# Performance work log

Measured on AMD Instinct MI355X. Metric: run time of the kernel, lower is better.

Reference implementation:

```python
"""One layer of a conditioned hybrid decoder trunk.

Layer l (sandwich norm + adaLN modulation from per-sequence vector c):
  mod = silu(c) @ W_ada + b_ada -> (shift1, scale1, gate1, shift2, scale2, gate2)
  h   = RMSNorm_pre(x) * (1 + scale1) + shift1
  [q_lat | kv_lat | k_rope | z | xBC | dt | gate_a | gate_b] = h @ W_in   (one combined projection)
  A   = MLA(q_lat, kv_lat, k_rope) @ W_oA          (multi-head latent attention, causal)
  Bo  = Mamba2_SSD(z, xBC, dt) @ W_oB              (grouped-head SSD, causal conv, chunked scan)
  mix = (sigmoid(gate_a) * A + sigmoid(gate_b) * Bo) @ W_out
  x   = x + gate1 * RMSNorm_post(mix)
  h2  = RMSNorm_pre2(x) * (1 + scale2) + shift2
  x   = x + gate2 * RMSNorm_post2(relu(h2 @ W1)^2 @ W2)

Inputs: x (BATCH, SEQ, D_MODEL) f32, c (BATCH, D_MODEL) f32, positions (BATCH, SEQ) int32,
plus per-layer parameters stacked on a leading DEPTH axis.
Output: (BATCH, SEQ, D_MODEL).
"""
import jax, jax.numpy as jnp
from jax import lax
import numpy as np

D_MODEL = 1024
BATCH = 16
SEQ = 4096
DEPTH = 1

MLA_HEADS = 8
QK_NOPE_DIM = 128
QK_ROPE_DIM = 64
V_HEAD_DIM = 128
Q_LORA_RANK = 256
KV_LORA_RANK = 256
ROPE_THETA = 10000.0
Q_BLOCK = 128
SSM_D_INNER = 2 * D_MODEL
SSM_HEAD_DIM = 64
SSM_HEADS = SSM_D_INNER // SSM_HEAD_DIM
SSM_GROUPS = 8
SSM_HEADS_PER_GROUP = SSM_HEADS // SSM_GROUPS
SSM_STATE = 128
CONV_WIDTH = 4
SSD_CHUNK = 128
CONV_CH = SSM_D_INNER + 2 * SSM_GROUPS * SSM_STATE
D_FF = 4 * D_MODEL
EPS = 1e-6
IN_SIZES = (Q_LORA_RANK, KV_LORA_RANK, QK_ROPE_DIM, SSM_D_INNER, CONV_CH, SSM_HEADS, D_MODEL, D_MODEL)
IN_COLS = Q_LORA_RANK + KV_LORA_RANK + QK_ROPE_DIM + SSM_D_INNER + CONV_CH + SSM_HEADS + 2 * D_MODEL


def rms_norm(x, g):
    xf = x.astype(jnp.float32)
    y = xf * lax.rsqrt(jnp.mean(xf * xf, axis=-1, keepdims=True) + EPS)
    return (y * g.astype(jnp.float32)).astype(x.dtype)


def split_cols(t, sizes):
    idx = [int(v) for v in np.cumsum(sizes)[:-1]]
    return jnp.split(t, idx, axis=-1)


def rope_tables(positions):
    half = QK_ROPE_DIM // 2
    inv = ROPE_THETA ** (-jnp.arange(half, dtype=jnp.float32) / half)
    ang = positions.astype(jnp.float32)[..., None] * inv
    return jnp.cos(ang), jnp.sin(ang)


def apply_rope(t, cos, sin):
    half = QK_ROPE_DIM // 2
    t1, t2 = t[..., :half], t[..., half:]
    return jnp.concatenate([t1 * cos - t2 * sin, t1 * sin + t2 * cos], axis=-1).astype(t.dtype)


def mla_attention(q_lat, kv_lat, k_rope, positions, g_q, g_kv, w_uq, w_ukv):
    """Causal MLA: low-rank compressed q and kv, decoupled shared rotary key."""
    B, S, _ = q_lat.shape
    q = (rms_norm(q_lat, g_q) @ w_uq).reshape(B, S, MLA_HEADS, QK_NOPE_DIM + QK_ROPE_DIM)
    q_nope, q_rope = q[..., :QK_NOPE_DIM], q[..., QK_NOPE_DIM:]
    kv = (rms_norm(kv_lat, g_kv) @ w_ukv).reshape(B, S, MLA_HEADS, QK_NOPE_DIM + V_HEAD_DIM)
    k_nope, v = kv[..., :QK_NOPE_DIM], kv[..., QK_NOPE_DIM:]
    cos, sin = rope_tables(positions)
    q_rope = apply_rope(q_rope, cos[:, :, None, :], sin[:, :, None, :])
    k_rope = apply_rope(k_rope, cos, sin)
    scale = (QK_NOPE_DIM + QK_ROPE_DIM) ** -0.5
    outs = []
    for i in range(S // Q_BLOCK):
        q0, q1 = i * Q_BLOCK, (i + 1) * Q_BLOCK
        s = (jnp.einsum('bqhd,bkhd->bhqk', q_nope[:, q0:q1], k_nope[:, :q1]).astype(jnp.float32)
             + jnp.einsum('bqhr,bkr->bhqk', q_rope[:, q0:q1], k_rope[:, :q1]).astype(jnp.float32)) * scale
        causal = jnp.arange(q1)[None, :] <= jnp.arange(q0, q1)[:, None]
        p = jax.nn.softmax(jnp.where(causal, s, -jnp.inf), axis=-1).astype(v.dtype)
        outs.append(jnp.einsum('bhqk,bkhd->bqhd', p, v[:, :q1]))
    return jnp.concatenate(outs, axis=1).reshape(B, S, MLA_HEADS * V_HEAD_DIM)


def causal_depthwise_conv(u, w, b):
    S = u.shape[1]
    up = jnp.pad(u, ((0, 0), (CONV_WIDTH - 1, 0), (0, 0)))
    out = b
    for k in range(CONV_WIDTH):
        out = out + up[:, k:k + S] * w[k]
    return out


def ssd_chunked(xh, dt, A, Bm, Cm):
    """Mamba-2 SSD, chunked form, zero initial state.
    xh (B,S,G,Hg,P), dt (B,S,G,Hg) f32, A (G,Hg) f32 negative, Bm/Cm (B,S,G,N)."""
    Bsz, S, G, Hg, P = xh.shape
    N = Bm.shape[-1]
    L = SSD_CHUNK
    nc = S // L
    xdt = (xh * dt[..., None]).reshape(Bsz, nc, L, G, Hg, P)
    a_cum = jnp.cumsum((dt * A).reshape(Bsz, nc, L, G, Hg), axis=2)
    Bc = Bm.reshape(Bsz, nc, L, G, N).astype(jnp.float32)
    Cc = Cm.reshape(Bsz, nc, L, G, N).astype(jnp.float32)
    seg = a_cum[:, :, :, None] - a_cum[:, :, None, :]
    tri = jnp.tril(jnp.ones((L, L), dtype=bool))[:, :, None, None]
    decay = jnp.exp(jnp.where(tri, seg, -jnp.inf))
    cb = jnp.einsum('bclgn,bcsgn->bclsg', Cc, Bc)
    y_diag = jnp.einsum('bclsg,bclsgh,bcsghp->bclghp', cb, decay, xdt)
    decay_to_end = jnp.exp(a_cum[:, :, -1:] - a_cum)
    states = jnp.einsum('bclgn,bclgh,bclghp->bcghpn', Bc, decay_to_end, xdt)
    chunk_decay = jnp.exp(a_cum[:, :, -1])

    def step(h, inp):
        s_c, d_c = inp
        return h * d_c[..., None, None] + s_c, h

    h0 = jnp.zeros((Bsz, G, Hg, P, N), dtype=states.dtype)
    _, h_prev = lax.scan(step, h0, (jnp.moveaxis(states, 1, 0), jnp.moveaxis(chunk_decay, 1, 0)))
    h_prev = jnp.moveaxis(h_prev, 0, 1)
    y_off = jnp.einsum('bclgn,bcghpn,bclgh->bclghp', Cc, h_prev, jnp.exp(a_cum))
    return (y_diag + y_off).reshape(Bsz, S, G, Hg, P)


def mamba2_mixer(z, xbc, dt_raw, conv_w, conv_b, dt_bias, a_log, d_skip, g_ssm_out):
    B, S, _ = z.shape
    xbc = jax.nn.silu(causal_depthwise_conv(xbc, conv_w, conv_b))
    xs, Bm, Cm = split_cols(xbc, (SSM_D_INNER, SSM_GROUPS * SSM_STATE, SSM_GROUPS * SSM_STATE))
    xh = xs.reshape(B, S, SSM_GROUPS, SSM_HEADS_PER_GROUP, SSM_HEAD_DIM)
    Bm = Bm.reshape(B, S, SSM_GROUPS, SSM_STATE)
    Cm = Cm.reshape(B, S, SSM_GROUPS, SSM_STATE)
    dt = jax.nn.softplus(dt_raw.astype(jnp.float32).reshape(B, S, SSM_GROUPS, SSM_HEADS_PER_GROUP)
                         + dt_bias.astype(jnp.float32).reshape(SSM_GROUPS, SSM_HEADS_PER_GROUP))
    A = -jnp.exp(a_log.astype(jnp.float32)).reshape(SSM_GROUPS, SSM_HEADS_PER_GROUP)
    y = ssd_chunked(xh, dt, A, Bm, Cm)
    y = y + d_skip.reshape(SSM_GROUPS, SSM_HEADS_PER_GROUP)[:, :, None] * xh
    y = y.reshape(B, S, SSM_D_INNER).astype(z.dtype)
    yg = (y * jax.nn.silu(z)).reshape(B, S, SSM_GROUPS, SSM_D_INNER // SSM_GROUPS)
    yg = rms_norm(yg, g_ssm_out.reshape(SSM_GROUPS, SSM_D_INNER // SSM_GROUPS))
    return yg.reshape(B, S, SSM_D_INNER)


def setup_inputs(seed: int = 0) -> dict:
    key = jax.random.key(seed)
    ks = jax.random.split(key, 32)
    f32 = jnp.float32

    def nrm(k, shape, scale):
        return jax.random.normal(k, shape, f32) * scale

    def gain(k, shape):
        return 1.0 + 0.05 * jax.random.normal(k, shape, f32)

    Ld = DEPTH
    x = jax.random.normal(ks[0], (BATCH, SEQ, D_MODEL), f32)
    c = jax.random.normal(ks[1], (BATCH, D_MODEL), f32)
    offs = jax.random.randint(ks[2], (BATCH, 1), 0, 2048, dtype=jnp.int32)
    positions = (offs + jnp.arange(SEQ, dtype=jnp.int32)[None, :]).astype(jnp.int32)
    dt0 = jnp.exp(jax.random.uniform(ks[16], (Ld, SSM_HEADS), f32, np.log(1e-3), np.log(1e-1)))
    return {
        "x": x,
        "c": c,
        "positions": positions,
        "w_ada": nrm(ks[3], (Ld, D_MODEL, 6 * D_MODEL), 0.5 * D_MODEL ** -0.5),
        "b_ada": nrm(ks[4], (Ld, 6 * D_MODEL), 0.01),
        "g_pre_mix": gain(ks[5], (Ld, D_MODEL)),
        "g_post_mix": gain(ks[6], (Ld, D_MODEL)),
        "w_in": nrm(ks[7], (Ld, D_MODEL, IN_COLS), D_MODEL ** -0.5),
        "g_q_lat": gain(ks[8], (Ld, Q_LORA_RANK)),
        "g_kv_lat": gain(ks[9], (Ld, KV_LORA_RANK)),
        "w_uq": nrm(ks[10], (Ld, Q_LORA_RANK, MLA_HEADS * (QK_NOPE_DIM + QK_ROPE_DIM)), Q_LORA_RANK ** -0.5),
        "w_ukv": nrm(ks[11], (Ld, KV_LORA_RANK, MLA_HEADS * (QK_NOPE_DIM + V_HEAD_DIM)), KV_LORA_RANK ** -0.5),
        "w_o_attn": nrm(ks[12], (Ld, MLA_HEADS * V_HEAD_DIM, D_MODEL), (MLA_HEADS * V_HEAD_DIM) ** -0.5),
        "conv_w": nrm(ks[13], (Ld, CONV_WIDTH, CONV_CH), CONV_WIDTH ** -0.5),
        "conv_b": nrm(ks[14], (Ld, CONV_CH), 0.01),
        "dt_bias": dt0 + jnp.log(-jnp.expm1(-dt0)),
        "a_log": jnp.log(jax.random.uniform(ks[17], (Ld, SSM_HEADS), f32, 1.0, 16.0)),
        "d_skip": gain(ks[18], (Ld, SSM_HEADS)),
        "g_ssm_out": gain(ks[19], (Ld, SSM_D_INNER)),
        "w_o_ssm": nrm(ks[20], (Ld, SSM_D_INNER, D_MODEL), SSM_D_INNER ** -0.5),
        "w_out": nrm(ks[21], (Ld, D_MODEL, D_MODEL), D_MODEL ** -0.5),
        "g_pre_mlp": gain(ks[22], (Ld, D_MODEL)),
        "g_post_mlp": gain(ks[23], (Ld, D_MODEL)),
        "w_ff1": nrm(ks[24], (Ld, D_MODEL, D_FF), D_MODEL ** -0.5),
        "w_ff2": nrm(ks[25], (Ld, D_FF, D_MODEL), D_FF ** -0.5),
    }


def reference(x, c, positions, w_ada, b_ada, g_pre_mix, g_post_mix, w_in, g_q_lat, g_kv_lat,
              w_uq, w_ukv, w_o_attn, conv_w, conv_b, dt_bias, a_log, d_skip, g_ssm_out,
              w_o_ssm, w_out, g_pre_mlp, g_post_mlp, w_ff1, w_ff2):
    sc = jax.nn.silu(c)
    for l in range(DEPTH):
        mod = sc @ w_ada[l] + b_ada[l]
        shift1, scale1, gate1, shift2, scale2, gate2 = [m[:, None, :] for m in jnp.split(mod, 6, axis=-1)]
        h = rms_norm(x, g_pre_mix[l]) * (1.0 + scale1) + shift1
        q_lat, kv_lat, k_rope, z, xbc, dt_raw, gate_a, gate_b = split_cols(h @ w_in[l], IN_SIZES)
        attn = mla_attention(q_lat, kv_lat, k_rope, positions, g_q_lat[l], g_kv_lat[l], w_uq[l], w_ukv[l]) @ w_o_attn[l]
        ssm = mamba2_mixer(z, xbc, dt_raw, conv_w[l], conv_b[l], dt_bias[l], a_log[l], d_skip[l], g_ssm_out[l]) @ w_o_ssm[l]
        merged = jax.nn.sigmoid(gate_a) * attn + jax.nn.sigmoid(gate_b) * ssm
        x = x + gate1 * rms_norm(merged @ w_out[l], g_post_mix[l])
        h2 = rms_norm(x, g_pre_mlp[l]) * (1.0 + scale2) + shift2
        ff = jnp.square(jax.nn.relu(h2 @ w_ff1[l])) @ w_ff2[l]
        x = x + gate2 * rms_norm(ff, g_post_mlp[l])
    return x
```

## Files before the change

### kernel.hip

```cpp
#include <hip/hip_runtime.h>
#include <hip/hip_cooperative_groups.h>
#include <cstdio>
#include <cstdint>
namespace cg = cooperative_groups;
#ifndef DUP_ATT
#define DUP_ATT 0
#endif
#ifndef DUP_SYNC
#define DUP_SYNC 0
#endif
#ifndef DUP_CONV
#define DUP_CONV 0
#endif
#ifndef DUP_SSDC
#define DUP_SSDC 0
#endif
#define GSYNC() do { xcd_barrier(xbar); if (DUP_SYNC) xcd_barrier(xbar); } while (0)

#define LAS __attribute__((address_space(3)))
typedef unsigned short bf16_t;
typedef short bf16x8 __attribute__((ext_vector_type(8)));
typedef float f32x4 __attribute__((ext_vector_type(4)));
typedef float f32x2 __attribute__((ext_vector_type(2)));
typedef float f32x16 __attribute__((ext_vector_type(16)));
typedef unsigned u32x4 __attribute__((ext_vector_type(4)));
typedef unsigned u32x2 __attribute__((ext_vector_type(2)));

__device__ __forceinline__ int ltid() { int t = threadIdx.x; asm volatile("" : "+v"(t)); return t; }
__device__ __forceinline__ int lbid() { int b = blockIdx.x; asm volatile("" : "+s"(b)); return b; }
// ... 154 lines not shown
                 WS_BC = 518 * MiB, WS_BT = 550 * MiB, WS_XT = 582 * MiB, WS_ATT = 646 * MiB, WS_ST = 678 * MiB, WS_HP = 806 * MiB, WS_SSM = 870 * MiB,
                 WS_END = 934 * MiB;
constexpr size_t WS_FF1 = WS_XBC, WS_MA = WS_QN, WS_MERGED = WS_KN, WS_MIX = WS_VT, WS_FF = WS_ATT;

__device__ const double ROPE_INV[32] = {1.0, 0.7498942093324559, 0.5623413251903491, 0.4216965034285822, 0.31622776601683794, 0.23713737056616552, 0.1778279410038923, 0.1333521432163324, 0.1, 0.07498942093324558, 0.05623413251903491, 0.042169650342858224, 0.03162277660168379, 0.023713737056616554, 0.01778279410038923, 0.01333521432163324, 0.01, 0.007498942093324558, 0.005623413251903491, 0.004216965034285823, 0.0031622776601683794, 0.0023713737056616554, 0.0017782794100389228, 0.001333521432163324, 0.001, 0.0007498942093324559, 0.0005623413251903491, 0.00042169650342858224, 0.00031622776601683794, 0.00023713737056616554, 0.00017782794100389227, 0.0001333521432163324};

__device__ __forceinline__ unsigned pk2(float lo, float hi) { return pg8::cvt_pk_bf16(lo, hi); }
__device__ __forceinline__ float bflo(unsigned w) { return __builtin_bit_cast(float, w << 16); }
__device__ __forceinline__ float bfhi(unsigned w) { return __builtin_bit_cast(float, w & 0xffff0000u); }
__device__ __forceinline__ float wave_sum(float v) {
#pragma unroll
    for (int o = 1; o < 64; o <<= 1) v += __shfl_xor(v, o);
    return v;
}
__device__ __forceinline__ void st8(bf16_t* p, f32x4 a, f32x4 b) { u32x4 w; w.x = pk2(a[0], a[1]); w.y = pk2(a[2], a[3]); w.z = pk2(b[0], b[1]); w.w = pk2(b[2], b[3]); *(u32x4*)p = w; }
__device__ __forceinline__ void ld8(const bf16_t* p, f32x4& a, f32x4& b) { const u32x4 w = *(const u32x4*)p; a[0] = bflo(w.x); a[1] = bfhi(w.x); a[2] = bflo(w.y); a[3] = bfhi(w.y); b[0] = bflo(w.z); b[1] = bfhi(w.z); b[2] = bflo(w.w); b[3] = bfhi(w.w); }
__device__ __forceinline__ float sigm(float x) { return 1.f / (1.f + __expf(-x)); }
__device__ __forceinline__ float silu(float x) { return x / (1.f + __expf(-x)); }
__device__ __forceinline__ float softplus(float x) {
    const float e = __expf(-fabsf(x));
    const float l = e < 0.03125f ? e * (1.f - e * (0.5f - e * (0.33333334f - 0.25f * e))) : __logf(1.f + e);
    return fmaxf(x, 0.f) + l;
}
__device__ __forceinline__ float dot4(f32x4 a) { return (a[0] * a[0] + a[1] * a[1]) + (a[2] * a[2] + a[3] * a[3]); }
#define LDS_WAIT() asm volatile("s_waitcnt lgkmcnt(0)" ::: "memory")

__device__ __forceinline__ int srcmap(int map, int r) {
    if (map == 0) return r;
    if (map == 1) {
        if (r < 512) return r;
        if (r < 6656) return r + 64;
        if (r < 8704) return r + 96;
        if (r < 8768) { const int j = r - 8704, g8 = j >> 3, e = j & 7; return 512 + (e < 4 ? 4 * g8 + e : 32 + 4 * g8 + (e - 4)); }
        if (r < 8800) return 6720 + (r - 8768);
        return -1;
    }
    if (map == 2) {
        if (r < 1024) return (r >> 7) * 192 + (r & 127);
        const int rr = r - 1024, h = rr >> 6, j = rr & 63, g8 = j >> 3, e = j & 7;
        return h * 192 + 128 + (e < 4 ? 4 * g8 + e : 32 + 4 * g8 + (e - 4));
    }
    if (map == 3) return (r >> 7) * 256 + (r & 127);
    return (r >> 7) * 256 + 128 + (r & 127);
}
__device__ __forceinline__ void transpose_item(const float* W, int K, int N, bf16_t* WT, int map, const float* ks, int nblk, LAS float* scr, int item, int lane) {
    const int kb = item / nblk, nb = item % nblk, k0 = 64 * kb, n0 = 32 * nb;
// ... 484 lines not shown
    EpiProj E{(bf16_t*)(ws + WS_QL), (bf16_t*)(ws + WS_KVL), (bf16_t*)(ws + WS_KR), (bf16_t*)(ws + WS_Z), (bf16_t*)(ws + WS_XBC), (bf16_t*)(ws + WS_SGA), (bf16_t*)(ws + WS_SGB),
              (float*)(ws + WS_DT), SSQ, SSQ + TT, (const float*)(ws + WS_ROPE), INF(15), tbase};
    pg8::gemm_phase<EpiProj, pg8::StaticOrder, true, true>(lds, g, S, E);
}
__device__ __forceinline__ void ph_upq(LAS unsigned char* lds, int tbase) {
    unsigned char* ws = WSB(); const int G = lgrid(), bx = lbid();
    pg8::Gemm g{(const bf16_t*)(ws + WS_QL), (const bf16_t*)(ws + WS_WUQ), TG, 1536, 256}; pg8::StaticOrder S; S.init(TG, 1536, G, bx);
    EpiQ E{(bf16_t*)(ws + WS_QN), (bf16_t*)(ws + WS_QR), (const float*)(ws + WS_SSQ), (const float*)(ws + WS_ROPE), tbase, 0.07216878364870322f * 1.4426950408889634f};
    pg8::gemm_phase<EpiQ, pg8::StaticOrder, true, true>(lds, g, S, E);
}
__device__ __forceinline__ void ph_upk(LAS unsigned char* lds, int tbase) {
    unsigned char* ws = WSB(); const int G = lgrid(), bx = lbid();
    pg8::Gemm g{(const bf16_t*)(ws + WS_KVL), (const bf16_t*)(ws + WS_WUKN), TG, 1024, 256}; pg8::StaticOrder S; S.init(TG, 1024, G, bx);
    EpiRowScale E{(bf16_t*)(ws + WS_KN), 1024, (const float*)(ws + WS_SSQ) + TT, tbase};
    pg8::gemm_phase<EpiRowScale, pg8::StaticOrder, true, true>(lds, g, S, E);
}
__device__ __forceinline__ void ph_upv(LAS unsigned char* lds, int tbase) {
    unsigned char* ws = WSB(); const int G = lgrid(), bx = lbid();
    pg8::Gemm g{(const bf16_t*)(ws + WS_WUV), (const bf16_t*)(ws + WS_KVL), 1024, TG, 256}; pg8::StaticOrder S; S.init(1024, TG, G, bx);
    EpiColScale E{(bf16_t*)(ws + WS_VT), TG, (const float*)(ws + WS_SSQ) + TT, tbase};
    pg8::gemm_phase<EpiColScale, pg8::StaticOrder, true, true>(lds, g, S, E);
}
__device__ __forceinline__ void ph_conv(LAS unsigned char* lds) {
    const int tid = ltid(), G = lgrid(), bx = lbid();
    unsigned char* ws = WSB(); const bf16_t* XBC = (const bf16_t*)(ws + WS_XBC);
    const float* conv_w = INF(13); const float* conv_b = INF(14);
    for (int item = bx; item < NB * 32 * 64; item += G) {
        const int slab = item & 63, c = (item >> 6) & 31, b = item >> 11;
        LAS unsigned char* tile = lds;
        for (int p = tid; p < 131 * 8; p += 512) { const int r = p >> 3, cc = p & 7; const int trow = c * 128 + r - 3;
            u32x4 v = {0u, 0u, 0u, 0u}; if (trow >= 0) v = *(const u32x4*)(XBC + (size_t)(b * SEQ + trow) * 4096 + slab * 64 + cc * 8);
            *(LAS u32x4*)(tile + r * 144 + cc * 16) = v; }
        __syncthreads();
        const int ch0 = slab * 64;
        if (slab < 48) {
            bf16_t* dst;
            if (slab < 32) { const int bl = (b * 32 + c) * 8 + (slab >> 2); dst = (bf16_t*)(ws + WS_XT) + ((size_t)(bl * 4 + (slab & 3)) * 64) * 128; }
            else { const int bl = (b * 32 + c) * 8 + ((slab - 32) >> 1); dst = (bf16_t*)(ws + WS_BT) + ((size_t)bl * 128 + ((slab - 32) & 1) * 64) * 128; }
#pragma unroll 1
            for (int q = 0; q < 2; ++q) { const int task = tid + 512 * q, ch = task & 63, l0 = (task >> 6) * 8;
                const float w0 = conv_w[ch0 + ch], w1 = conv_w[4096 + ch0 + ch], w2 = conv_w[8192 + ch0 + ch], w3 = conv_w[12288 + ch0 + ch], bb = conv_b[ch0 + ch];
                float uu[11];
#pragma unroll
                for (int i = 0; i < 11; ++i) uu[i] = __builtin_bit_cast(float, (unsigned)(*(const LAS unsigned short*)(tile + (l0 + i) * 144 + ch * 2)) << 16);
                float ov[8];
#pragma unroll
                for (int j = 0; j < 8; ++j) ov[j] = silu(bb + w0 * uu[j] + w1 * uu[j + 1] + w2 * uu[j + 2] + w3 * uu[j + 3]);
                u32x4 w; w.x = pk2(ov[0], ov[1]); w.y = pk2(ov[2], ov[3]); w.z = pk2(ov[4], ov[5]); w.w = pk2(ov[6], ov[7]);
                *(u32x4*)(dst + (size_t)ch * 128 + l0) = w; }
        }
        if (slab >= 32) {
            const int s2 = slab - (slab < 48 ? 32 : 48); const int bl = (b * 32 + c) * 8 + (s2 >> 1);
            bf16_t* dst = (bf16_t*)(ws + (slab < 48 ? WS_BC : WS_CC)) + (size_t)bl * 128 * 128 + (s2 & 1) * 64;
#pragma unroll 1
            for (int q = 0; q < 2; ++q) { const int task = tid + 512 * q, cgp = task & 7, l = task >> 3; const int chb = ch0 + cgp * 8;
                f32x4 a0 = *(const f32x4*)(conv_b + chb), a1 = *(const f32x4*)(conv_b + chb + 4);
#pragma unroll
                for (int k = 0; k < 4; ++k) { const u32x4 uw = *(const LAS u32x4*)(tile + (l + k) * 144 + cgp * 16);
                    const f32x4 wa = *(const f32x4*)(conv_w + k * 4096 + chb), wb = *(const f32x4*)(conv_w + k * 4096 + chb + 4);
                    const f32x4 u0 = {bflo(uw.x), bfhi(uw.x), bflo(uw.y), bfhi(uw.y)}, u1 = {bflo(uw.z), bfhi(uw.z), bflo(uw.w), bfhi(uw.w)};
                    a0 += wa * u0; a1 += wb * u1; }
#pragma unroll
                for (int e = 0; e < 4; ++e) { a0[e] = silu(a0[e]); a1[e] = silu(a1[e]); }
                st8(dst + (size_t)l * 128 + cgp * 8, a0, a1); }
        }
        __syncthreads();
    }
}
__device__ __forceinline__ void ph_states(LAS unsigned char* lds) {
    const int tid = ltid(), lane = tid & 63, wid = __builtin_amdgcn_readfirstlane(tid >> 6), G = lgrid(), bx = lbid();
    unsigned char* ws = WSB(); const float* DT = (const float*)(ws + WS_DT); float* DEC = (float*)(ws + WS_DEC); const float* a_log = INF(16);
    for (int item = bx; item < NB * 32 * 8; item += G) {
        const int bl = item, g = item & 7, c = (item >> 3) & 31, b = item >> 8;
        LAS unsigned char* XTs = lds; LAS unsigned char* BTs = lds + 256 * SP;
        LAS float* dts = (LAS float*)(lds + 384 * SP); LAS float* acs = dts + 512; LAS float* wsc = acs + 512;
        ld_tile(XTs, (const bf16_t*)(ws + WS_XT) + (size_t)bl * 4 * 8192, 256); ld_tile(BTs, (const bf16_t*)(ws + WS_BT) + (size_t)bl * 16384, 128);
        chunk_prep(dts, acs, DT, b * SEQ + c * 128, g, a_log);
        { const int hh = tid >> 7; wsc[tid] = dts[tid] * __expf(acs[hh * 128 + 127] - acs[tid]); }
        if (tid < 4) DEC[(b * 32 + c) * 32 + g * 4 + tid] = __expf(acs[tid * 128 + 127]);
        __syncthreads();
        const int r32 = lane & 31, hf = lane >> 5, pb = wid >> 2, nb = wid & 3;
#pragma unroll 1
        for (int hh = 0; hh < 4; ++hh) {
            f32x16 acc;
#pragma unroll
            for (int r = 0; r < 16; ++r) acc[r] = 0.f;
#pragma unroll 2
            for (int ks = 0; ks < 8; ++ks) {
                const u32x4 xa = *(const LAS u32x4*)(XTs + (hh * 64 + pb * 32 + r32) * SP + (ks * 16 + hf * 8) * 2);
                const LAS f32x4* wp = (const LAS f32x4*)(wsc + hh * 128 + ks * 16 + hf * 8); const f32x4 w0 = wp[0], w1 = wp[1];
// ... 14 lines not shown
    unsigned char* ws = WSB(); const float* ST = (const float*)(ws + WS_ST); bf16_t* HP = (bf16_t*)(ws + WS_HP); const float* DEC = (const float*)(ws + WS_DEC);
    for (int e = bx * 512 + tid; e < NB * 32 * 2048; e += G * 512) {
        const int bgh = e >> 11, pn4 = e & 2047, b = bgh >> 5, gh = bgh & 31;
        f32x4 st = {0.f, 0.f, 0.f, 0.f};
#pragma unroll 4
        for (int c = 0; c < 32; ++c) { const size_t off = ((size_t)((b * 32 + c) * 32 + gh)) * 8192 + pn4 * 4;
            const f32x4 s = *(const f32x4*)(ST + off); u32x2 w; w.x = pk2(st[0], st[1]); w.y = pk2(st[2], st[3]); *(u32x2*)(HP + off) = w;
            st = st * DEC[(b * 32 + c) * 32 + gh] + s; }
    }
}
__device__ __forceinline__ void ph_attn(LAS unsigned char* lds) {
    const int G = lgrid(), bx = lbid();
    unsigned char* ws = WSB();
    const bf16_t* QN = (const bf16_t*)(ws + WS_QN); const bf16_t* QR = (const bf16_t*)(ws + WS_QR); const bf16_t* KN = (const bf16_t*)(ws + WS_KN);
    const bf16_t* KR = (const bf16_t*)(ws + WS_KR); const bf16_t* VT = (const bf16_t*)(ws + WS_VT); bf16_t* ATT = (bf16_t*)(ws + WS_ATT);
    for (int pi = bx; pi < NB * 64; pi += G) { const int b = pi >> 6, h = (pi >> 3) & 7, j = pi & 7;
#pragma unroll 1
        for (int k = 0; k < 2; ++k) attn_unit(lds, QN, QR, KN, KR, VT, ATT, b, h, k ? j : 15 - j); }
    __syncthreads();
}
__device__ __forceinline__ void ph_ssdc(LAS unsigned char* lds) {
    const int tid = ltid(), lane = tid & 63, wid = __builtin_amdgcn_readfirstlane(tid >> 6), G = lgrid(), bx = lbid();
    unsigned char* ws = WSB(); const float* DT = (const float*)(ws + WS_DT); const float* a_log = INF(16);
    for (int item = bx; item < NB * 32 * 8; item += G) {
        const int bl = item, g = item & 7, c = (item >> 3) & 31, b = item >> 8;
        const int trow0 = b * SEQ + c * 128;
        LAS unsigned char* Cs = lds; LAS unsigned char* Bs = lds + 128 * SP; LAS unsigned char* Ms = lds + 256 * SP;
        LAS unsigned char* XTs = Bs; LAS unsigned char* HPs = Bs + 64 * SP;
        LAS float* dts = (LAS float*)(lds + 384 * SP); LAS float* acs = dts + 512; LAS float* rowp = acs + 512;
        ld_tile(Cs, (const bf16_t*)(ws + WS_CC) + (size_t)bl * 16384, 128); ld_tile(Bs, (const bf16_t*)(ws + WS_BC) + (size_t)bl * 16384, 128);
        chunk_prep(dts, acs, DT, trow0, g, a_log);
        const int r32 = lane & 31, hf = lane >> 5;
        const int lb = wid >> 1, sb0 = (wid & 1) * 2;
        f32x16 cb[2];
#pragma unroll
        for (int j = 0; j < 2; ++j) {
#pragma unroll
            for (int r = 0; r < 16; ++r) cb[j][r] = 0.f;
#pragma unroll 2
            for (int ks = 0; ks < 8; ++ks) cb[j] = __builtin_amdgcn_mfma_f32_32x32x16_bf16(ldsfrag(Cs, lb * 32 + r32, ks * 16 + hf * 8), ldsfrag(Bs, (sb0 + j) * 32 + r32, ks * 16 + hf * 8), cb[j], 0, 0, 0);
        }
        __syncthreads();
        const int pb = wid & 1, lq = wid >> 1;
        float ssq = 0.f;
        bf16_t* op = (bf16_t*)(ws + WS_SSM) + (size_t)(trow0 + lq * 32 + r32) * 2048 + g * 256 + pb * 32 + 4 * hf;
#pragma unroll 1
        for (int hh = 0; hh < 4; ++hh) {
            ld_tile(XTs, (const bf16_t*)(ws + WS_XT) + ((size_t)bl * 4 + hh) * 8192, 64); ld_tile(HPs, (const bf16_t*)(ws + WS_HP) + ((size_t)bl * 4 + hh) * 8192, 64);
            const float dsk = INF(17)[g * 4 + hh];
#pragma unroll
            for (int j = 0; j < 2; ++j) { const int s = (sb0 + j) * 32 + r32; const float as = acs[hh * 128 + s], ds = dts[hh * 128 + s];
#pragma unroll
                for (int r = 0; r < 16; ++r) { const int l = lb * 32 + (r & 3) + 8 * (r >> 2) + 4 * hf;
                    const float al = acs[hh * 128 + l];
                    float val = cb[j][r] * __expf(fminf(al - as, 0.f)) * ds;
                    if (s == l) val += dsk;
                    if (s > l) val = 0.f;
                    *(LAS unsigned short*)(Ms + l * SP + s * 2) = (unsigned short)(pk2(val, 0.f) & 0xffffu); } }
            __syncthreads();
            f32x16 yd;
#pragma unroll
            for (int r = 0; r < 16; ++r) yd[r] = 0.f;
#pragma unroll 2
            for (int ks = 0; ks < 8; ++ks) yd = __builtin_amdgcn_mfma_f32_32x32x16_bf16(ldsfrag(HPs, pb * 32 + r32, ks * 16 + hf * 8), ldsfrag(Cs, lq * 32 + r32, ks * 16 + hf * 8), yd, 0, 0, 0);
            const float ea = __expf(acs[hh * 128 + lq * 32 + r32]);
#pragma unroll
            for (int r = 0; r < 16; ++r) yd[r] *= ea;
#pragma unroll 2
            for (int ks = 0; ks < 8; ++ks) yd = __builtin_amdgcn_mfma_f32_32x32x16_bf16(ldsfrag(XTs, pb * 32 + r32, ks * 16 + hf * 8), ldsfrag(Ms, lq * 32 + r32, ks * 16 + hf * 8), yd, 0, 0, 0);
            const bf16_t* zp = (const bf16_t*)(ws + WS_Z) + (size_t)(trow0 + lq * 32 + r32) * 2048 + g * 256 + hh * 64 + pb * 32 + 4 * hf;
#pragma unroll
            for (int rg = 0; rg < 4; ++rg) { const u32x2 zw = *(const u32x2*)(zp + 8 * rg); const float zz[4] = {bflo(zw.x), bfhi(zw.x), bflo(zw.y), bfhi(zw.y)};
                float v[4];
#pragma unroll
                for (int e = 0; e < 4; ++e) { v[e] = yd[4 * rg + e] * silu(zz[e]); ssq += v[e] * v[e]; }
                u32x2 w; w.x = pk2(v[0], v[1]); w.y = pk2(v[2], v[3]); *(u32x2*)(op + hh * 64 + 8 * rg) = w; }
            __syncthreads();
        }
        asm volatile("s_waitcnt vmcnt(0)" ::: "memory");
        rowp[(pb * 2 + hf) * 128 + lq * 32 + r32] = ssq;
        __syncthreads();
        { const int l = lq * 32 + r32; const float rs = rsqrtf((rowp[l] + rowp[128 + l] + rowp[256 + l] + rowp[384 + l]) * (1.f / 256.f) + EPS);
          const float* gp = INF(18) + g * 256 + pb * 32 + 4 * hf;
#pragma unroll 1
          for (int hh = 0; hh < 4; ++hh)
#pragma unroll
              for (int rg = 0; rg < 4; ++rg) { const f32x4 gs = *(const f32x4*)(gp + hh * 64 + 8 * rg);
                  const unsigned long long yraw = __hip_atomic_load((const unsigned long long*)(op + hh * 64 + 8 * rg), __ATOMIC_RELAXED, __HIP_MEMORY_SCOPE_AGENT);
                  u32x2 yw; yw.x = (unsigned)yraw; yw.y = (unsigned)(yraw >> 32);
                  u32x2 w; w.x = pk2(bflo(yw.x) * rs * gs[0], bfhi(yw.x) * rs * gs[1]); w.y = pk2(bflo(yw.y) * rs * gs[2], bfhi(yw.y) * rs * gs[3]);
                  *(u32x2*)(op + hh * 64 + 8 * rg) = w; } }
        __syncthreads();
    }
}
__device__ __forceinline__ void ph_merge_a(LAS unsigned char* lds) {
    unsigned char* ws = WSB(); const int G = lgrid(), bx = lbid();
    pg8::Gemm g{(const bf16_t*)(ws + WS_ATT), (const bf16_t*)(ws + WS_WOA), TG, 1024, 1024}; pg8::StaticOrder S; S.init(TG, 1024, G, bx);
    EpiGate<0> E{(bf16_t*)(ws + WS_MA), (const bf16_t*)(ws + WS_SGA), nullptr};
    pg8::gemm_phase<EpiGate<0>, pg8::StaticOrder, true, true>(lds, g, S, E);
    asm volatile("s_waitcnt vmcnt(0)" ::: "memory");
}
__device__ __forceinline__ void ph_merge_b(LAS unsigned char* lds) {
    unsigned char* ws = WSB(); const int G = lgrid(), bx = lbid();
    pg8::Gemm g{(const bf16_t*)(ws + WS_SSM), (const bf16_t*)(ws + WS_WOB), TG, 1024, 2048}; pg8::StaticOrder S; S.init(TG, 1024, G, bx);
    EpiGate<1> E{(bf16_t*)(ws + WS_MERGED), (const bf16_t*)(ws + WS_SGB), (const bf16_t*)(ws + WS_MA)};
    pg8::gemm_phase<EpiGate<1>, pg8::StaticOrder, true, true>(lds, g, S, E);
}
__device__ __forceinline__ void ph_mix(LAS unsigned char* lds, int tbase) {
    unsigned char* ws = WSB(); const int G = lgrid(), bx = lbid();
    pg8::Gemm g{(const bf16_t*)(ws + WS_MERGED), (const bf16_t*)(ws + WS_WOUT), TG, 1024, 1024}; pg8::StaticOrder S; S.init(TG, 1024, G, bx);
    EpiSsq E{(bf16_t*)(ws + WS_MIX), 1024, (float*)(ws + WS_SSQ) + 2 * TT, tbase};
    pg8::gemm_phase<EpiSsq, pg8::StaticOrder, true, true>(lds, g, S, E);
}
__device__ __forceinline__ void ph_x1rows(int tbase) {
    const int tid = ltid(), lane = tid & 63, wid = __builtin_amdgcn_readfirstlane(tid >> 6), G = lgrid(), bx = lbid();
    const int gw = bx * 8 + wid, NGW = G * 8;
// ... 20 lines not shown
}
__device__ __forceinline__ void ph_ff2(LAS unsigned char* lds, int tbase) {
    unsigned char* ws = WSB(); const int G = lgrid(), bx = lbid();
    pg8::Gemm g{(const bf16_t*)(ws + WS_FF1), (const bf16_t*)(ws + WS_WFF2), TG, 1024, 4096}; pg8::StaticOrder S; S.init(TG, 1024, G, bx);
    EpiSsq E{(bf16_t*)(ws + WS_FF), 1024, (float*)(ws + WS_SSQ) + 3 * TT, tbase};
    pg8::gemm_phase<EpiSsq, pg8::StaticOrder, true, true>(lds, g, S, E);
}

__global__ void __launch_bounds__(512, 2) mega(Args a) {
    extern __shared__ __attribute__((aligned(16))) unsigned char lds_raw[];
    LAS unsigned char* lds = (LAS unsigned char*)lds_raw;
    cg::grid_group grid = cg::this_grid();
    volatile LAS unsigned* bst = (volatile LAS unsigned*)(lds + LDS_BYTES - 64);
    if (threadIdx.x < 2) bst[threadIdx.x] = 0u;
    __syncthreads();
    XcdBarrier xbar = xcd_barrier_post((unsigned*)a.ws, bst);
#ifndef NO_MOD
    ph_mod(lds);
#endif
#ifndef NO_WCP
    ph_wcopy(lds);
#endif
    ph_rope_zero();
    grid.sync();
#pragma unroll 1
    for (int rd = 0; rd < NROUND; ++rd) {
        const int tbase = rd * TG;
        if (rd > 0) ph_final_rows(tbase - TG);
        ph_hrows(tbase);
        GSYNC();
#ifndef NO_GB
        ph_proj(lds, tbase);
#endif
        GSYNC();
#ifndef NO_GC
        ph_upq(lds, tbase); ph_upk(lds, tbase); ph_upv(lds, tbase);
#endif
#ifndef NO_CONV
        ph_conv(lds);
        if (DUP_CONV) ph_conv(lds);
#endif
        GSYNC();
#ifndef NO_PD
        ph_states(lds);
#endif
        GSYNC();
        ph_scan();
        GSYNC();
#ifndef NO_ATT
        ph_attn(lds);
        if (DUP_ATT) ph_attn(lds);
#endif
#ifndef NO_SSDC
        ph_ssdc(lds);
        if (DUP_SSDC) ph_ssdc(lds);
#endif
        GSYNC();
#ifndef NO_GG
        ph_merge_a(lds); ph_merge_b(lds);
#endif
        GSYNC();
#ifndef NO_GH
        ph_mix(lds, tbase);
#endif
        GSYNC();
        ph_x1rows(tbase);
        GSYNC();
#ifndef NO_GJ
        ph_ff1(lds);
#endif
        GSYNC();
#ifndef NO_GK
        ph_ff2(lds, tbase);
#endif
        GSYNC();
    }
    ph_final_rows(TT - TG);
}


extern "C" void kernel_launch(void* const* d_in, const int* in_sizes, int n_in, void* d_out, int out_size, void* d_ws, size_t ws_size, hipStream_t stream) {
    static int grid = 0;
    if (grid == 0) {
        if (n_in != 25 || out_size != TT * DM || ws_size < WS_END) { fprintf(stderr, "kernel_launch: unexpected problem (n_in %d out %d ws %zu)\n", n_in, out_size, ws_size); grid = -1; return; }
        int dev = 0, cus = 0, per_cu = 0;
        hipGetDevice(&dev); hipDeviceGetAttribute(&cus, hipDeviceAttributeMultiprocessorCount, dev);
        hipFuncSetAttribute((const void*)mega, hipFuncAttributeMaxDynamicSharedMemorySize, LDS_BYTES);
        hipOccupancyMaxActiveBlocksPerMultiprocessor(&per_cu, (const void*)mega, 512, LDS_BYTES);
        (void)hipGetLastError();
// ... 13 lines not shown
```

Measured before the change: 6.756 ms.

## Make conv per-wave and restructure SSD chunk kernel to skip causal-masked tiles

The causal conv phase now gives each wave its own work item with a private LDS tile, loaded straight from registers, so block-wide __syncthreads per item are gone and the weights stay in registers across a 16-step loop. The SSD chunk phase is restructured: C, B and X tiles are all loaded once into XOR-swizzled LDS, the decay prefix scan is done in-kernel with wave shuffles, and each wave owns one head. Each wave builds the masked CB tile per 32x32 block, iterates only over causally needed sub-blocks, and keeps outputs in registers for the RMSNorm rather than re-reading global memory. It also adds DUP_* profiling macros, which are off by default. The risks are higher register pressure from the yacc arrays and uneven load across waves from the triangular loop.

```diff
diff --git a/kernel.hip b/kernel.hip
--- a/kernel.hip
+++ b/kernel.hip
@@ -5,6 +5,15 @@
 namespace cg = cooperative_groups;
 #ifndef DUP_ATT
 #define DUP_ATT 0
+#endif
+#ifndef DUP_P0
+#define DUP_P0 0
+#endif
+#ifndef DUP_SS
+#define DUP_SS 0
+#endif
+#ifndef DUP_ROWS
+#define DUP_ROWS 0
 #endif
 #ifndef DUP_SYNC
 #define DUP_SYNC 0
@@ -205,6 +214,7 @@
     const float l = e < 0.03125f ? e * (1.f - e * (0.5f - e * (0.33333334f - 0.25f * e))) : __logf(1.f + e);
     return fmaxf(x, 0.f) + l;
 }
+__device__ __forceinline__ float bf2f_lds(const LAS unsigned char* p) { return __builtin_bit_cast(float, (unsigned)(*(const LAS unsigned short*)p) << 16); }
 __device__ __forceinline__ float dot4(f32x4 a) { return (a[0] * a[0] + a[1] * a[1]) + (a[2] * a[2] + a[3] * a[3]); }
 #define LDS_WAIT() asm volatile("s_waitcnt lgkmcnt(0)" ::: "memory")
 
@@ -735,50 +745,69 @@
     pg8::gemm_phase<EpiColScale, pg8::StaticOrder, true, true>(lds, g, S, E);
 }
 __device__ __forceinline__ void ph_conv(LAS unsigned char* lds) {
-    const int tid = ltid(), G = lgrid(), bx = lbid();
+    const int tid = ltid(), lane = tid & 63, wid = __builtin_amdgcn_readfirstlane(tid >> 6), G = lgrid(), bx = lbid();
+    const int gw = bx * 8 + wid, NGW = G * 8;
     unsigned char* ws = WSB(); const bf16_t* XBC = (const bf16_t*)(ws + WS_XBC);
     const float* conv_w = INF(13); const float* conv_b = INF(14);
-    for (int item = bx; item < NB * 32 * 64; item += G) {
+    LAS unsigned char* tile = lds + wid * 16768;
+    for (int item = gw; item < NB * 32 * 64; item += NGW) {
         const int slab = item & 63, c = (item >> 6) & 31, b = item >> 11;
-        LAS unsigned char* tile = lds;
-        for (int p = tid; p < 131 * 8; p += 512) { const int r = p >> 3, cc = p & 7; const int trow = c * 128 + r - 3;
-            u32x4 v = {0u, 0u, 0u, 0u}; if (trow >= 0) v = *(const u32x4*)(XBC + (size_t)(b * SEQ + trow) * 4096 + slab * 64 + cc * 8);
-            *(LAS u32x4*)(tile + r * 144 + cc * 16) = v; }
-        __syncthreads();
         const int ch0 = slab * 64;
+        {
+            u32x4 v[16];
+            const bf16_t* src = XBC + (unsigned)((b * SEQ + c * 128) * 4096 + ch0);
+#pragma unroll
+            for (int i = 0; i < 16; ++i) { const int p = i * 64 + lane; v[i] = *(const u32x4*)(src + (unsigned)((p >> 3) * 4096 + (p & 7) * 8)); }
+            u32x4 hv = {0u, 0u, 0u, 0u};
+            if (lane < 24 && c > 0) hv = *(const u32x4*)(XBC + (unsigned)((b * SEQ + c * 128 - 3 + (lane >> 3)) * 4096 + ch0 + (lane & 7) * 8));
+#pragma unroll
+            for (int i = 0; i < 16; ++i) { const int p = i * 64 + lane; *(LAS u32x4*)(tile + (3 + (p >> 3)) * 128 + (p & 7) * 16) = v[i]; }
+            if (lane < 24) *(LAS u32x4*)(tile + (lane >> 3) * 128 + (lane & 7) * 16) = hv;
+        }
+        LDS_WAIT(); __builtin_amdgcn_wave_barrier();
         if (slab < 48) {
             bf16_t* dst;
             if (slab < 32) { const int bl = (b * 32 + c) * 8 + (slab >> 2); dst = (bf16_t*)(ws + WS_XT) + ((size_t)(bl * 4 + (slab & 3)) * 64) * 128; }
             else { const int bl = (b * 32 + c) * 8 + ((slab - 32) >> 1); dst = (bf16_t*)(ws + WS_BT) + ((size_t)bl * 128 + ((slab - 32) & 1) * 64) * 128; }
-#pragma unroll 1
-            for (int q = 0; q < 2; ++q) { const int task = tid + 512 * q, ch = task & 63, l0 = (task >> 6) * 8;
-                const float w0 = conv_w[ch0 + ch], w1 = conv_w[4096 + ch0 + ch], w2 = conv_w[8192 + ch0 + ch], w3 = conv_w[12288 + ch0 + ch], bb = conv_b[ch0 + ch];
-                float uu[11];
-#pragma unroll
-                for (int i = 0; i < 11; ++i) uu[i] = __builtin_bit_cast(float, (unsigned)(*(const LAS unsigned short*)(tile + (l0 + i) * 144 + ch * 2)) << 16);
+            const int ch = lane;
+            const float w0 = conv_w[ch0 + ch], w1 = conv_w[4096 + ch0 + ch], w2 = conv_w[8192 + ch0 + ch], w3 = conv_w[12288 + ch0 + ch], bb = conv_b[ch0 + ch];
+            const LAS unsigned char* tp = tile + ch * 2;
+            float u0 = bf2f_lds(tp), u1 = bf2f_lds(tp + 128), u2 = bf2f_lds(tp + 256);
+#pragma unroll 2
+            for (int q = 0; q < 16; ++q) {
+                float uu[11]; uu[0] = u0; uu[1] = u1; uu[2] = u2;
+#pragma unroll
+                for (int i = 0; i < 8; ++i) uu[3 + i] = bf2f_lds(tp + (q * 8 + 3 + i) * 128);
                 float ov[8];
 #pragma unroll
                 for (int j = 0; j < 8; ++j) ov[j] = silu(bb + w0 * uu[j] + w1 * uu[j + 1] + w2 * uu[j + 2] + w3 * uu[j + 3]);
                 u32x4 w; w.x = pk2(ov[0], ov[1]); w.y = pk2(ov[2], ov[3]); w.z = pk2(ov[4], ov[5]); w.w = pk2(ov[6], ov[7]);
-                *(u32x4*)(dst + (size_t)ch * 128 + l0) = w; }
+                *(u32x4*)(dst + (unsigned)(ch * 128 + q * 8)) = w;
+                u0 = uu[8]; u1 = uu[9]; u2 = uu[10];
+            }
         }
         if (slab >= 32) {
             const int s2 = slab - (slab < 48 ? 32 : 48); const int bl = (b * 32 + c) * 8 + (s2 >> 1);
             bf16_t* dst = (bf16_t*)(ws + (slab < 48 ? WS_BC : WS_CC)) + (size_t)bl * 128 * 128 + (s2 & 1) * 64;
-#pragma unroll 1
-            for (int q = 0; q < 2; ++q) { const int task = tid + 512 * q, cgp = task & 7, l = task >> 3; const int chb = ch0 + cgp * 8;
-                f32x4 a0 = *(const f32x4*)(conv_b + chb), a1 = *(const f32x4*)(conv_b + chb + 4);
-#pragma unroll
-                for (int k = 0; k < 4; ++k) { const u32x4 uw = *(const LAS u32x4*)(tile + (l + k) * 144 + cgp * 16);
-                    const f32x4 wa = *(const f32x4*)(conv_w + k * 4096 + chb), wb = *(const f32x4*)(conv_w + k * 4096 + chb + 4);
-                    const f32x4 u0 = {bflo(uw.x), bfhi(uw.x), bflo(uw.y), bfhi(uw.y)}, u1 = {bflo(uw.z), bfhi(uw.z), bflo(uw.w), bfhi(uw.w)};
-                    a0 += wa * u0; a1 += wb * u1; }
+            const int cgp = lane & 7, lr = lane >> 3, chb = ch0 + cgp * 8;
+            f32x4 wa[4], wb[4];
+#pragma unroll
+            for (int k = 0; k < 4; ++k) { wa[k] = *(const f32x4*)(conv_w + k * 4096 + chb); wb[k] = *(const f32x4*)(conv_w + k * 4096 + chb + 4); }
+            const f32x4 b0 = *(const f32x4*)(conv_b + chb), b1 = *(const f32x4*)(conv_b + chb + 4);
+#pragma unroll 2
+            for (int q = 0; q < 16; ++q) { const int l = q * 8 + lr;
+                f32x4 a0 = b0, a1 = b1;
+#pragma unroll
+                for (int k = 0; k < 4; ++k) { const u32x4 uw = *(const LAS u32x4*)(tile + (l + k) * 128 + cgp * 16);
+                    const f32x4 x0 = {bflo(uw.x), bfhi(uw.x), bflo(uw.y), bfhi(uw.y)}, x1 = {bflo(uw.z), bfhi(uw.z), bflo(uw.w), bfhi(uw.w)};
+                    a0 += wa[k] * x0; a1 += wb[k] * x1; }
 #pragma unroll
                 for (int e = 0; e < 4; ++e) { a0[e] = silu(a0[e]); a1[e] = silu(a1[e]); }
-                st8(dst + (size_t)l * 128 + cgp * 8, a0, a1); }
-        }
-        __syncthreads();
-    }
+                st8(dst + (unsigned)(l * 128 + cgp * 8), a0, a1); }
+        }
+        LDS_WAIT(); __builtin_amdgcn_wave_barrier();
+    }
+    __syncthreads();
 }
 __device__ __forceinline__ void ph_states(LAS unsigned char* lds) {
     const int tid = ltid(), lane = tid & 63, wid = __builtin_amdgcn_readfirstlane(tid >> 6), G = lgrid(), bx = lbid();
@@ -839,76 +868,133 @@
 __device__ __forceinline__ void ph_ssdc(LAS unsigned char* lds) {
     const int tid = ltid(), lane = tid & 63, wid = __builtin_amdgcn_readfirstlane(tid >> 6), G = lgrid(), bx = lbid();
     unsigned char* ws = WSB(); const float* DT = (const float*)(ws + WS_DT); const float* a_log = INF(16);
+    LAS unsigned char* Cs = lds; LAS unsigned char* Bs = lds + 32768; LAS unsigned char* XTs = lds + 65536;
+    LAS float* dts = (LAS float*)(lds + 131072); LAS float* acs = dts + 512; LAS float* rowp = acs + 512;
+    const int r32 = lane & 31, hf = lane >> 5, h = wid >> 1, wl = wid & 1;
     for (int item = bx; item < NB * 32 * 8; item += G) {
         const int bl = item, g = item & 7, c = (item >> 3) & 31, b = item >> 8;
         const int trow0 = b * SEQ + c * 128;
-        LAS unsigned char* Cs = lds; LAS unsigned char* Bs = lds + 128 * SP; LAS unsigned char* Ms = lds + 256 * SP;
-        LAS unsigned char* XTs = Bs; LAS unsigned char* HPs = Bs + 64 * SP;
-        LAS float* dts = (LAS float*)(lds + 384 * SP); LAS float* acs = dts + 512; LAS float* rowp = acs + 512;
-        ld_tile(Cs, (const bf16_t*)(ws + WS_CC) + (size_t)bl * 16384, 128); ld_tile(Bs, (const bf16_t*)(ws + WS_BC) + (size_t)bl * 16384, 128);
-        chunk_prep(dts, acs, DT, trow0, g, a_log);
-        const int r32 = lane & 31, hf = lane >> 5;
-        const int lb = wid >> 1, sb0 = (wid & 1) * 2;
-        f32x16 cb[2];
-#pragma unroll
-        for (int j = 0; j < 2; ++j) {
-#pragma unroll
-            for (int r = 0; r < 16; ++r) cb[j][r] = 0.f;
-#pragma unroll 2
-            for (int ks = 0; ks < 8; ++ks) cb[j] = __builtin_amdgcn_mfma_f32_32x32x16_bf16(ldsfrag(Cs, lb * 32 + r32, ks * 16 + hf * 8), ldsfrag(Bs, (sb0 + j) * 32 + r32, ks * 16 + hf * 8), cb[j], 0, 0, 0);
+        {
+            int tid = ltid(); const int lane = tid & 63;
+            const bf16_t* cc = (const bf16_t*)(ws + WS_CC) + (size_t)bl * 16384; const bf16_t* bc = (const bf16_t*)(ws + WS_BC) + (size_t)bl * 16384; const bf16_t* xt = (const bf16_t*)(ws + WS_XT) + (size_t)bl * 32768;
+            {
+                u32x4 v[8];
+#pragma unroll
+                for (int i = 0; i < 4; ++i) { v[i] = *(const u32x4*)(cc + (unsigned)((tid + 512 * i) * 8)); v[4 + i] = *(const u32x4*)(bc + (unsigned)((tid + 512 * i) * 8)); }
+#pragma unroll
+                for (int i = 0; i < 4; ++i) { const int p = tid + 512 * i, r = p >> 4, cp = (p & 15) ^ (r & 15);
+                    *(LAS u32x4*)(Cs + r * 256 + cp * 16) = v[i]; *(LAS u32x4*)(Bs + r * 256 + cp * 16) = v[4 + i]; }
+            }
+            asm volatile("" ::: "memory");
+            {
+                u32x4 v[8];
+#pragma unroll
+                for (int i = 0; i < 8; ++i) v[i] = *(const u32x4*)(xt + (unsigned)((tid + 512 * i) * 8));
+#pragma unroll
+                for (int i = 0; i < 8; ++i) { const int p = tid + 512 * i, r = p >> 4, cp = (p & 15) ^ (r & 15); *(LAS u32x4*)(XTs + r * 256 + cp * 16) = v[i]; }
+            }
+            if (wid < 4) {
+                const float A = -__expf(a_log[g * 4 + wid]);
+                const float d0 = DT[(unsigned)((trow0 + 2 * lane) * 32 + g * 4 + wid)], d1 = DT[(unsigned)((trow0 + 2 * lane + 1) * 32 + g * 4 + wid)];
+                const float x0 = d0 * A, x1 = x0 + d1 * A;
+                float incl = x1;
+#pragma unroll
+                for (int o = 1; o < 64; o <<= 1) { const float t = __shfl_up(incl, o); if (lane >= o) incl += t; }
+                const float excl = incl - x1;
+                acs[wid * 128 + 2 * lane] = excl + x0; acs[wid * 128 + 2 * lane + 1] = excl + x1;
+                dts[wid * 128 + 2 * lane] = d0; dts[wid * 128 + 2 * lane + 1] = d1;
+            }
         }
         __syncthreads();
-        const int pb = wid & 1, lq = wid >> 1;
-        float ssq = 0.f;
-        bf16_t* op = (bf16_t*)(ws + WS_SSM) + (size_t)(trow0 + lq * 32 + r32) * 2048 + g * 256 + pb * 32 + 4 * hf;
+        f32x16 yacc[2][2];
+#pragma unroll
+        for (int li = 0; li < 2; ++li)
+#pragma unroll
+            for (int pb = 0; pb < 2; ++pb)
+#pragma unroll
+                for (int r = 0; r < 16; ++r) yacc[li][pb][r] = 0.f;
+        const int sw = r32 & 15;
+#pragma unroll
+        for (int pb = 0; pb < 2; ++pb) {
+            const bf16_t* hp = (const bf16_t*)(ws + WS_HP) + ((size_t)bl * 4 + h) * 8192 + (unsigned)((pb * 32 + r32) * 128 + hf * 8);
+            bf16x8 hpf[8];
+#pragma unroll
+            for (int ks = 0; ks < 8; ++ks) hpf[ks] = *(const bf16x8*)(hp + ks * 16);
+#pragma unroll
+            for (int li = 0; li < 2; ++li) { const int lb = li == 0 ? (wl ? 1 : 0) : (wl ? 2 : 3);
+                const LAS unsigned char* crow = Cs + (lb * 32 + r32) * 256;
+#pragma unroll
+                for (int ks = 0; ks < 8; ++ks) yacc[li][pb] = __builtin_amdgcn_mfma_f32_32x32x16_bf16(hpf[ks], *(const LAS bf16x8*)(crow + (((2 * ks + hf) ^ sw) * 16)), yacc[li][pb], 0, 0, 0);
+            }
+        }
+        const float dsk = INF(17)[g * 4 + h];
+#pragma unroll
+        for (int li = 0; li < 2; ++li) {
+            const int lb = li == 0 ? (wl ? 1 : 0) : (wl ? 2 : 3);
+            const int l = lb * 32 + r32;
+            const float al = acs[h * 128 + l];
+            { const float ea = __expf(al);
+#pragma unroll
+              for (int pb = 0; pb < 2; ++pb)
+#pragma unroll
+                  for (int r = 0; r < 16; ++r) yacc[li][pb][r] *= ea; }
+            const LAS unsigned char* crow = Cs + (lb * 32 + r32) * 256;
 #pragma unroll 1
-        for (int hh = 0; hh < 4; ++hh) {
-            ld_tile(XTs, (const bf16_t*)(ws + WS_XT) + ((size_t)bl * 4 + hh) * 8192, 64); ld_tile(HPs, (const bf16_t*)(ws + WS_HP) + ((size_t)bl * 4 + hh) * 8192, 64);
-            const float dsk = INF(17)[g * 4 + hh];
-#pragma unroll
-            for (int j = 0; j < 2; ++j) { const int s = (sb0 + j) * 32 + r32; const float as = acs[hh * 128 + s], ds = dts[hh * 128 + s];
-#pragma unroll
-                for (int r = 0; r < 16; ++r) { const int l = lb * 32 + (r & 3) + 8 * (r >> 2) + 4 * hf;
-                    const float al = acs[hh * 128 + l];
-                    float val = cb[j][r] * __expf(fminf(al - as, 0.f)) * ds;
-                    if (s == l) val += dsk;
-                    if (s > l) val = 0.f;
-                    *(LAS unsigned short*)(Ms + l * SP + s * 2) = (unsigned short)(pk2(val, 0.f) & 0xffffu); } }
-            __syncthreads();
-            f32x16 yd;
-#pragma unroll
-            for (int r = 0; r < 16; ++r) yd[r] = 0.f;
-#pragma unroll 2
-            for (int ks = 0; ks < 8; ++ks) yd = __builtin_amdgcn_mfma_f32_32x32x16_bf16(ldsfrag(HPs, pb * 32 + r32, ks * 16 + hf * 8), ldsfrag(Cs, lq * 32 + r32, ks * 16 + hf * 8), yd, 0, 0, 0);
-            const float ea = __expf(acs[hh * 128 + lq * 32 + r32]);
-#pragma unroll
-            for (int r = 0; r < 16; ++r) yd[r] *= ea;
-#pragma unroll 2
-            for (int ks = 0; ks < 8; ++ks) yd = __builtin_amdgcn_mfma_f32_32x32x16_bf16(ldsfrag(XTs, pb * 32 + r32, ks * 16 + hf * 8), ldsfrag(Ms, lq * 32 + r32, ks * 16 + hf * 8), yd, 0, 0, 0);
-            const bf16_t* zp = (const bf16_t*)(ws + WS_Z) + (size_t)(trow0 + lq * 32 + r32) * 2048 + g * 256 + hh * 64 + pb * 32 + 4 * hf;
-#pragma unroll
-            for (int rg = 0; rg < 4; ++rg) { const u32x2 zw = *(const u32x2*)(zp + 8 * rg); const float zz[4] = {bflo(zw.x), bfhi(zw.x), bflo(zw.y), bfhi(zw.y)};
-                float v[4];
-#pragma unroll
-                for (int e = 0; e < 4; ++e) { v[e] = yd[4 * rg + e] * silu(zz[e]); ssq += v[e] * v[e]; }
-                u32x2 w; w.x = pk2(v[0], v[1]); w.y = pk2(v[2], v[3]); *(u32x2*)(op + hh * 64 + 8 * rg) = w; }
-            __syncthreads();
-        }
-        asm volatile("s_waitcnt vmcnt(0)" ::: "memory");
-        rowp[(pb * 2 + hf) * 128 + lq * 32 + r32] = ssq;
+            for (int sb = 0; sb <= lb; ++sb) {
+                f32x16 cbt;
+#pragma unroll
+                for (int r = 0; r < 16; ++r) cbt[r] = 0.f;
+                const LAS unsigned char* brow = Bs + (sb * 32 + r32) * 256;
+#pragma unroll
+                for (int ks = 0; ks < 8; ++ks) cbt = __builtin_amdgcn_mfma_f32_32x32x16_bf16(*(const LAS bf16x8*)(brow + (((2 * ks + hf) ^ sw) * 16)), *(const LAS bf16x8*)(crow + (((2 * ks + hf) ^ sw) * 16)), cbt, 0, 0, 0);
+                bf16x8 mt[2];
+                { unsigned pk[8];
+#pragma unroll
+                  for (int rg = 0; rg < 4; ++rg) { const int s0 = sb * 32 + 8 * rg + 4 * hf;
+                      const f32x4 as4 = *(const LAS f32x4*)(acs + h * 128 + s0), ds4 = *(const LAS f32x4*)(dts + h * 128 + s0);
+                      float mv[4];
+#pragma unroll
+                      for (int e = 0; e < 4; ++e) { const int s = s0 + e; float val = cbt[4 * rg + e] * __expf(fminf(al - as4[e], 0.f)) * ds4[e];
+                          if (s == l) val += dsk;
+                          if (s > l) val = 0.f;
+                          mv[e] = val; }
+                      pk[2 * rg] = pk2(mv[0], mv[1]); pk[2 * rg + 1] = pk2(mv[2], mv[3]); }
+                  u32x4 w0 = {pk[0], pk[1], pk[2], pk[3]}, w1 = {pk[4], pk[5], pk[6], pk[7]};
+                  mt[0] = __builtin_bit_cast(bf16x8, w0); mt[1] = __builtin_bit_cast(bf16x8, w1); }
+#pragma unroll
+                for (int pb = 0; pb < 2; ++pb) { const LAS unsigned char* xrow = XTs + (h * 64 + pb * 32 + r32) * 256 + hf * 8;
+#pragma unroll
+                    for (int s2 = 0; s2 < 2; ++s2) { const int cpi = sb * 4 + s2 * 2;
+                        const u32x2 lo = *(const LAS u32x2*)(xrow + ((cpi ^ sw) * 16)), hi = *(const LAS u32x2*)(xrow + (((cpi + 1) ^ sw) * 16));
+                        u32x4 w = {lo.x, lo.y, hi.x, hi.y};
+                        yacc[li][pb] = __builtin_amdgcn_mfma_f32_32x32x16_bf16(__builtin_bit_cast(bf16x8, w), mt[s2], yacc[li][pb], 0, 0, 0); } }
+            }
+        }
+#pragma unroll
+        for (int li = 0; li < 2; ++li) { const int lb = li == 0 ? (wl ? 1 : 0) : (wl ? 2 : 3); const int l = lb * 32 + r32;
+            const bf16_t* zp = (const bf16_t*)(ws + WS_Z) + (unsigned)((trow0 + l) * 2048 + g * 256 + h * 64 + 4 * hf);
+            float ssq = 0.f;
+#pragma unroll
+            for (int pb = 0; pb < 2; ++pb)
+#pragma unroll
+                for (int rg = 0; rg < 4; ++rg) { const u32x2 zw = *(const u32x2*)(zp + pb * 32 + 8 * rg); const float zz[4] = {bflo(zw.x), bfhi(zw.x), bflo(zw.y), bfhi(zw.y)};
+#pragma unroll
+                    for (int e = 0; e < 4; ++e) { const float v = yacc[li][pb][4 * rg + e] * silu(zz[e]); yacc[li][pb][4 * rg + e] = v; ssq += v * v; } }
+            ssq += __shfl_xor(ssq, 32);
+            if (hf == 0) rowp[h * 128 + l] = ssq; }
         __syncthreads();
-        { const int l = lq * 32 + r32; const float rs = rsqrtf((rowp[l] + rowp[128 + l] + rowp[256 + l] + rowp[384 + l]) * (1.f / 256.f) + EPS);
-          const float* gp = INF(18) + g * 256 + pb * 32 + 4 * hf;
-#pragma unroll 1
-          for (int hh = 0; hh < 4; ++hh)
-#pragma unroll
-              for (int rg = 0; rg < 4; ++rg) { const f32x4 gs = *(const f32x4*)(gp + hh * 64 + 8 * rg);
-                  const unsigned long long yraw = __hip_atomic_load((const unsigned long long*)(op + hh * 64 + 8 * rg), __ATOMIC_RELAXED, __HIP_MEMORY_SCOPE_AGENT);
-                  u32x2 yw; yw.x = (unsigned)yraw; yw.y = (unsigned)(yraw >> 32);
-                  u32x2 w; w.x = pk2(bflo(yw.x) * rs * gs[0], bfhi(yw.x) * rs * gs[1]); w.y = pk2(bflo(yw.y) * rs * gs[2], bfhi(yw.y) * rs * gs[3]);
-                  *(u32x2*)(op + hh * 64 + 8 * rg) = w; } }
-        __syncthreads();
-    }
+#pragma unroll
+        for (int li = 0; li < 2; ++li) { const int lb = li == 0 ? (wl ? 1 : 0) : (wl ? 2 : 3); const int l = lb * 32 + r32;
+            const float rs = rsqrtf((rowp[l] + rowp[128 + l] + rowp[256 + l] + rowp[384 + l]) * (1.f / 256.f) + EPS);
+            bf16_t* op = (bf16_t*)(ws + WS_SSM) + (unsigned)((trow0 + l) * 2048 + g * 256 + h * 64 + 4 * hf); const float* gp = INF(18) + g * 256 + h * 64 + 4 * hf;
+#pragma unroll
+            for (int pb = 0; pb < 2; ++pb)
+#pragma unroll
+                for (int rg = 0; rg < 4; ++rg) { const f32x4 gs = *(const f32x4*)(gp + pb * 32 + 8 * rg);
+                    u32x2 w; w.x = pk2(yacc[li][pb][4 * rg] * rs * gs[0], yacc[li][pb][4 * rg + 1] * rs * gs[1]); w.y = pk2(yacc[li][pb][4 * rg + 2] * rs * gs[2], yacc[li][pb][4 * rg + 3] * rs * gs[3]);
+                    *(u32x2*)(op + pb * 32 + 8 * rg) = w; } }
+    }
+    __syncthreads();
 }
 __device__ __forceinline__ void ph_merge_a(LAS unsigned char* lds) {
     unsigned char* ws = WSB(); const int G = lgrid(), bx = lbid();
@@ -975,12 +1061,14 @@
     ph_wcopy(lds);
 #endif
     ph_rope_zero();
+    if (DUP_P0) { ph_mod(lds); ph_wcopy(lds); ph_rope_zero(); }
     grid.sync();
 #pragma unroll 1
     for (int rd = 0; rd < NROUND; ++rd) {
         const int tbase = rd * TG;
         if (rd > 0) ph_final_rows(tbase - TG);
         ph_hrows(tbase);
+        if (DUP_ROWS) ph_hrows(tbase);
         GSYNC();
 #ifndef NO_GB
         ph_proj(lds, tbase);
@@ -996,9 +1084,11 @@
         GSYNC();
 #ifndef NO_PD
         ph_states(lds);
+        if (DUP_SS) ph_states(lds);
 #endif
         GSYNC();
         ph_scan();
+        if (DUP_SS) ph_scan();
         GSYNC();
 #ifndef NO_ATT
         ph_attn(lds);
@@ -1018,6 +1108,7 @@
 #endif
         GSYNC();
         ph_x1rows(tbase);
+        if (DUP_ROWS) ph_x1rows(tbase);
         GSYNC();
 #ifndef NO_GJ
         ph_ff1(lds);
```

New measurement: 6.271 ms. 7.2% less time.
